# Optimization experiments

Measured on AMD Instinct MI355X. Metric: run time of the kernel, lower is better.

## Reference

```python
"""Hybrid streaming-encoder trunk: DEPTH layers of a Griffin-style parallel-branch block.

Each layer:
  h   = RMSNorm(x)
  one combined input projection h @ w_in, columns partitioned into
      [gMLP u | gMLP v | diff-attn q | diff-attn k | diff-attn v | conv B | conv C | conv x | 3 gates]
  branch A: chunked gMLP spatial gating (128-position blocks, lower-triangular W_s per head group)
  branch B: differential attention (two softmax maps per head, learned lambda), QK-norm, ALiBi,
            block-causal 64-frame chunk mask, swept over 128-query blocks with growing key prefix
  branch C: short gated conv  B * causal_dwconv3(C * x)
  each branch projected to D_MODEL, merged by per-channel sigmoid gates, one output projection, residual
  then RMSNorm -> squared-ReLU MLP (4*D_MODEL) -> residual.
Input x: (BATCH, SEQ, D_MODEL) float32. Output: (BATCH, SEQ, D_MODEL).
Per-layer parameters are stacked on a leading DEPTH axis.
"""
import math
import jax, jax.numpy as jnp
from jax import lax
import numpy as np

D_MODEL = 1024
BATCH = 4
SEQ = 4096
DEPTH = 2

CHUNK = 64
Q_BLOCK = 128
A_WIDTH = D_MODEL // 2
A_GROUPS = 4
A_GROUP_DIM = A_WIDTH // A_GROUPS
A_BLOCK = 128
B_HEADS = 4
B_HEAD_DIM = 64
B_V_DIM = 2 * B_HEAD_DIM
B_QK = B_HEADS * 2 * B_HEAD_DIM
B_VW = B_HEADS * B_V_DIM
C_WIDTH = D_MODEL // 2
CONV_K = 3
N_BRANCH = 3
D_FF = 4 * D_MODEL
SPLIT_SIZES = [A_WIDTH, A_WIDTH, B_QK, B_QK, B_VW, C_WIDTH, C_WIDTH, C_WIDTH, N_BRANCH * D_MODEL]
N_IN = int(sum(SPLIT_SIZES))
SPLIT_IDX = [int(v) for v in np.cumsum(SPLIT_SIZES)[:-1]]
EPS = 1e-6


def rms_norm(x, w):
    xf = x.astype(jnp.float32)
    y = xf * lax.rsqrt(jnp.mean(xf * xf, axis=-1, keepdims=True) + EPS)
    return (y * w.astype(jnp.float32)).astype(x.dtype)


def alibi_slopes(n_heads):
    return 2.0 ** (-8.0 * jnp.arange(1, n_heads + 1, dtype=jnp.float32) / n_heads)


def gmlp_spatial_gating(a_u, a_v, vnorm_w, ws, bs):
    b, s, _ = a_u.shape
    u = jax.nn.gelu(a_u)
    v = rms_norm(jax.nn.gelu(a_v), vnorm_w)
    vb = v.reshape(b, s // A_BLOCK, A_BLOCK, A_GROUPS, A_GROUP_DIM)
    causal = jnp.tril(jnp.ones((A_BLOCK, A_BLOCK), dtype=ws.dtype))
    ws_c = ws * causal[None]
    sv = jnp.einsum('gts,bnsgc->bntgc', ws_c, vb) + bs.T[:, :, None]
    return u * sv.reshape(b, s, A_WIDTH)


def differential_attention(q, k, v, lam, slopes):
    s_len = q.shape[1]
    scale = B_HEAD_DIM ** -0.5
    outs = []
    for i in range(s_len // Q_BLOCK):
        kv_len = (i + 1) * Q_BLOCK
        q_blk = q[:, i * Q_BLOCK:kv_len]
        k_blk = k[:, :kv_len]
        v_blk = v[:, :kv_len]
        sc = jnp.einsum('bqhmd,bkhmd->bhmqk', q_blk, k_blk).astype(jnp.float32) * scale
        qpos = i * Q_BLOCK + jnp.arange(Q_BLOCK)
        kpos = jnp.arange(kv_len)
        dist = jnp.abs(qpos[:, None] - kpos[None, :]).astype(jnp.float32)
        bias = -slopes[:, None, None, None] * dist
        mask = (kpos[None, :] // CHUNK) <= (qpos[:, None] // CHUNK)
        p = jax.nn.softmax(jnp.where(mask, sc + bias, -jnp.inf), axis=-1)
        a = p[:, :, 0] - lam * p[:, :, 1]
        outs.append(jnp.einsum('bhqk,bkhe->bqhe', a.astype(v.dtype), v_blk))
    return jnp.concatenate(outs, axis=1)


def causal_depthwise_conv(z, w):
    kern = w.astype(z.dtype)[:, None, :]
    return lax.conv_general_dilated(z, kern, window_strides=(1,), padding=[(CONV_K - 1, 0)],
                                    dimension_numbers=('NWC', 'WIO', 'NWC'),
                                    feature_group_count=z.shape[-1])


def setup_inputs(seed: int = 0) -> dict:
    key = jax.random.key(seed)
    ks = jax.random.split(key, 24)
    L, D = DEPTH, D_MODEL
    nrm = lambda k, shape, sc: jax.random.normal(k, shape, jnp.float32) * sc
    tri = jnp.tril(jnp.ones((A_BLOCK, A_BLOCK), jnp.float32))
    return {
        "x": nrm(ks[0], (BATCH, SEQ, D), 1.0),
        "norm1_w": 1.0 + nrm(ks[1], (L, D), 0.02),
        "w_in": nrm(ks[2], (L, D, N_IN), D ** -0.5),
        "gate_b": nrm(ks[3], (L, N_BRANCH, D), 0.02),
        "a_vnorm_w": 1.0 + nrm(ks[4], (L, A_WIDTH), 0.02),
        "a_ws": nrm(ks[5], (L, A_GROUPS, A_BLOCK, A_BLOCK), 0.5 * A_BLOCK ** -0.5) * tri,
        "a_bs": 1.0 + nrm(ks[6], (L, A_GROUPS, A_BLOCK), 0.02),
        "b_qnorm_w": 1.0 + nrm(ks[7], (L, 2, B_HEAD_DIM), 0.02),
        "b_knorm_w": 1.0 + nrm(ks[8], (L, 2, B_HEAD_DIM), 0.02),
        "b_lam": nrm(ks[9], (L, 4, B_HEAD_DIM), 0.1),
        "b_subnorm_w": 1.0 + nrm(ks[10], (L, B_V_DIM), 0.02),
        "c_conv_w": nrm(ks[11], (L, CONV_K, C_WIDTH), CONV_K ** -0.5),
        "w_br_a": nrm(ks[12], (L, A_WIDTH, D), A_WIDTH ** -0.5),
        "w_br_b": nrm(ks[13], (L, B_VW, D), B_VW ** -0.5),
        "w_br_c": nrm(ks[14], (L, C_WIDTH, D), C_WIDTH ** -0.5),
        "w_out": nrm(ks[15], (L, D, D), D ** -0.5),
        "norm2_w": 1.0 + nrm(ks[16], (L, D), 0.02),
        "w_ff1": nrm(ks[17], (L, D, D_FF), D ** -0.5),
        "w_ff2": nrm(ks[18], (L, D_FF, D), D_FF ** -0.5),
    }


def reference(x, norm1_w, w_in, gate_b, a_vnorm_w, a_ws, a_bs, b_qnorm_w, b_knorm_w, b_lam,
              b_subnorm_w, c_conv_w, w_br_a, w_br_b, w_br_c, w_out, norm2_w, w_ff1, w_ff2):
    b, s, d = x.shape
    slopes = alibi_slopes(B_HEADS)
    for l in range(DEPTH):
        h = rms_norm(x, norm1_w[l])
        proj = h @ w_in[l]
        a_u, a_v, q, k, v, c_b, c_c, c_x, g_pre = jnp.split(proj, SPLIT_IDX, axis=-1)

        y_a = gmlp_spatial_gating(a_u, a_v, a_vnorm_w[l], a_ws[l], a_bs[l])

        q = rms_norm(q.reshape(b, s, B_HEADS, 2, B_HEAD_DIM), b_qnorm_w[l])
        k = rms_norm(k.reshape(b, s, B_HEADS, 2, B_HEAD_DIM), b_knorm_w[l])
        v = v.reshape(b, s, B_HEADS, B_V_DIM)
        lam_p = b_lam[l].astype(jnp.float32)
        lambda_init = 0.8 - 0.6 * math.exp(-0.3 * l)
        lam = (jnp.exp(jnp.sum(lam_p[0] * lam_p[1])) - jnp.exp(jnp.sum(lam_p[2] * lam_p[3]))
               + lambda_init)
        o = differential_attention(q, k, v, lam, slopes)
        o = rms_norm(o, b_subnorm_w[l]) * (1.0 - lambda_init)
        y_b = o.reshape(b, s, B_VW)

        y_c = c_b * causal_depthwise_conv(c_c * c_x, c_conv_w[l])

        gates = jax.nn.sigmoid((g_pre.reshape(b, s, N_BRANCH, d) + gate_b[l]).astype(jnp.float32)).astype(x.dtype)
        merged = (gates[:, :, 0] * (y_a @ w_br_a[l])
                  + gates[:, :, 1] * (y_b @ w_br_b[l])
                  + gates[:, :, 2] * (y_c @ w_br_c[l]))
        x = x + merged @ w_out[l]

        h2 = rms_norm(x, norm2_w[l])
        x = x + jnp.square(jax.nn.relu(h2 @ w_ff1[l])) @ w_ff2[l]
    return x
```

## Files before the change

### kernel.hip

```cpp
#include <hip/hip_runtime.h>
#include <hip/hip_cooperative_groups.h>
#include <cstdio>
#include <cstdint>
namespace cg = cooperative_groups;

#ifndef PROBE
#define PROBE 0
#endif
#ifndef MK_MULTI
#define MK_MULTI 0
#endif

namespace pg8 {
#define PG8_LAS __attribute__((address_space(3)))
typedef unsigned short bf16_t;
typedef short bf16x8 __attribute__((ext_vector_type(8)));
typedef float f32x4 __attribute__((ext_vector_type(4)));
typedef unsigned u32x4 __attribute__((ext_vector_type(4)));
typedef unsigned u32x2 __attribute__((ext_vector_type(2)));
constexpr int BM = 256, BK = 64, HALF = 128, HTB = HALF * BK * 2, STAGE_BYTES = 8 * HTB, NXCD = 8, WGM = 8;

__host__ __device__ __forceinline__ int lds_byte(int r, int c) { const int st = (r >> 4) * 2 + (c >> 5), rr = r & 15, cc = c & 31, ob = rr * 64 + cc * 2; return st * 1024 + (ob ^ (((ob >> 9) & 1) << 5)); }
__host__ __device__ __forceinline__ void stage_rc(int b, int& R, int& C) { const int st = b / 1024, sb = b % 1024, swz = sb ^ (((sb >> 9) & 1) << 5); R = (st >> 1) * 16 + swz / 64; C = (st & 1) * 32 + (swz % 64) / 2; }
__host__ __device__ __forceinline__ int perm32(int rho) { const int n = rho >> 4, i = rho & 15; return 8 * (i >> 2) + 4 * n + (i & 3); }
// ... 223 lines not shown
    return t + ((d >> 5) << 7) + (g << 5) + (d & 31);
}

struct EpiInProj {
    static constexpr bool PERM = true, ACCUM = false;
    bf16_t* PM; unsigned char* G8; const float* rowss; const float* gate_b; const float* qnw; const float* knw;
    __device__ __forceinline__ void operator()(f32x4 (&acc)[2][2][4][2], const pg8::Unit& u, int wr, int wc, int fr, int fq) const {
        const int row0 = u.pm * 256 + wr * 64 + fr;
        float rs[2][4];
#pragma unroll
        for (int ai = 0; ai < 2; ++ai)
#pragma unroll
            for (int m = 0; m < 4; ++m) rs[ai][m] = rsqrtf(rowss[row0 + ai * 128 + m * 16] * (1.f / DM) + EPS);
        const int pn = u.pn;
        if (pn < 4) {
            const int col0 = pn * 256 + wc * 32 + 8 * fq;
#pragma unroll
            for (int ai = 0; ai < 2; ++ai)
#pragma unroll
                for (int m = 0; m < 4; ++m) { bf16_t* rowp = PM + (size_t)(row0 + ai * 128 + m * 16) * NPM + col0; const float r = rs[ai][m];
#pragma unroll
                    for (int bj = 0; bj < 2; ++bj) { const f32x4 v0 = acc[ai][bj][m][0] * r, v1 = acc[ai][bj][m][1] * r; u32x4 w;
                        w.x = cvt_pk_bf16(gelu_tanh(v0[0]), gelu_tanh(v0[1])); w.y = cvt_pk_bf16(gelu_tanh(v0[2]), gelu_tanh(v0[3]));
                        w.z = cvt_pk_bf16(gelu_tanh(v1[0]), gelu_tanh(v1[1])); w.w = cvt_pk_bf16(gelu_tanh(v1[2]), gelu_tanh(v1[3]));
                        *(u32x4*)(rowp + bj * 128) = w; } }
        } else if (pn < 8) {
            const bool isq = pn < 6;
            const float* nw = (isq ? qnw : knw) + (wc & 1) * 64 + 8 * fq;
            const float extra = isq ? 0.125f * LOG2E : 1.f;
            float wv[2][8];
#pragma unroll
            for (int bj = 0; bj < 2; ++bj)
#pragma unroll
                for (int i = 0; i < 8; ++i) wv[bj][i] = nw[32 * bj + i] * extra;
            const int col0 = pn * 256 + 64 * wc + 8 * fq;
#pragma unroll
            for (int ai = 0; ai < 2; ++ai)
#pragma unroll
                for (int m = 0; m < 4; ++m) { bf16_t* rowp = PM + (size_t)(row0 + ai * 128 + m * 16) * NPM + col0; const float r = rs[ai][m];
                    f32x4 v[2][2]; float ss = 0.f;
#pragma unroll
                    for (int bj = 0; bj < 2; ++bj)
#pragma unroll
                        for (int n = 0; n < 2; ++n) { v[bj][n] = acc[ai][bj][m][n] * r; const f32x4 x = v[bj][n]; ss += (x[0] * x[0] + x[1] * x[1]) + (x[2] * x[2] + x[3] * x[3]); }
                    ss += __shfl_xor(ss, 16); ss += __shfl_xor(ss, 32);
                    const float rn = rsqrtf(ss * (1.f / 64.f) + EPS);
#pragma unroll
                    for (int bj = 0; bj < 2; ++bj) { const f32x4 v0 = v[bj][0] * rn, v1 = v[bj][1] * rn; u32x4 w;
                        w.x = cvt_pk_bf16(v0[0] * wv[bj][0], v0[1] * wv[bj][1]); w.y = cvt_pk_bf16(v0[2] * wv[bj][2], v0[3] * wv[bj][3]);
                        w.z = cvt_pk_bf16(v1[0] * wv[bj][4], v1[1] * wv[bj][5]); w.w = cvt_pk_bf16(v1[2] * wv[bj][6], v1[3] * wv[bj][7]);
                        *(u32x4*)(rowp + bj * 32) = w; } }
        } else if (pn < 16) {
            const int col0 = pn * 256 + wc * 32 + 8 * fq;
#pragma unroll
            for (int ai = 0; ai < 2; ++ai)
#pragma unroll
                for (int m = 0; m < 4; ++m) { bf16_t* rowp = PM + (size_t)(row0 + ai * 128 + m * 16) * NPM + col0; const float r = rs[ai][m];
#pragma unroll
                    for (int bj = 0; bj < 2; ++bj) { const f32x4 v0 = acc[ai][bj][m][0] * r, v1 = acc[ai][bj][m][1] * r; u32x4 w;
                        w.x = cvt_pk_bf16(v0[0], v0[1]); w.y = cvt_pk_bf16(v0[2], v0[3]); w.z = cvt_pk_bf16(v1[0], v1[1]); w.w = cvt_pk_bf16(v1[2], v1[3]);
                        *(u32x4*)(rowp + bj * 128) = w; } }
        } else {
            const int col0 = (pn - 16) * 256 + wc * 32 + 8 * fq;
            f32x4 bv[2][2];
#pragma unroll
            for (int bj = 0; bj < 2; ++bj)
#pragma unroll
                for (int n = 0; n < 2; ++n) bv[bj][n] = *(const f32x4*)(gate_b + col0 + bj * 128 + 4 * n);
#pragma unroll
            for (int ai = 0; ai < 2; ++ai)
#pragma unroll
                for (int m = 0; m < 4; ++m) { unsigned char* rowp = G8 + (size_t)(row0 + ai * 128 + m * 16) * NG + col0; const float r = rs[ai][m];
#pragma unroll
                    for (int bj = 0; bj < 2; ++bj) { unsigned q[8];
#pragma unroll
                        for (int n = 0; n < 2; ++n)
#pragma unroll
                            for (int e = 0; e < 4; ++e) { const float gx = sigmoidf(acc[ai][bj][m][n][e] * r + bv[bj][n][e]); q[4 * n + e] = (unsigned)__builtin_fminf(gx * 256.f, 255.f); }
                        u32x2 w; w.x = q[0] | (q[1] << 8) | (q[2] << 16) | (q[3] << 24); w.y = q[4] | (q[5] << 8) | (q[6] << 16) | (q[7] << 24);
                        *(u32x2*)(rowp + bj * 128) = w; } }
        }
    }
};

struct EpiBranch {
    static constexpr bool PERM = true, ACCUM = true;
    bf16_t* O; const unsigned char* G8;
    __device__ __forceinline__ void operator()(f32x4 (&acc)[2][2][4][2], const pg8::Unit& u, int wr, int wc, int fr, int fq) const {
        const int row0 = u.pm * 256 + wr * 64 + fr, col0 = u.pn * 256 + wc * 32 + 8 * fq, j = u.j;
#pragma unroll
        for (int ai = 0; ai < 2; ++ai)
#pragma unroll
            for (int m = 0; m < 4; ++m) { const size_t row = (size_t)(row0 + ai * 128 + m * 16);
#pragma unroll
                for (int bj = 0; bj < 2; ++bj) {
                    const u32x2 ga = *(const u32x2*)(G8 + row * NG + j * 1024 + col0 + bj * 128);
                    float f[8];
#pragma unroll
                    for (int e = 0; e < 4; ++e) { f[e] = g8f((ga.x >> (8 * e)) & 0xffu); f[4 + e] = g8f((ga.y >> (8 * e)) & 0xffu); }
                    if (j < 2) {
                        const u32x2 gb = *(const u32x2*)(G8 + row * NG + (j + 1) * 1024 + col0 + bj * 128);
#pragma unroll
                        for (int e = 0; e < 4; ++e) { f[e] *= __builtin_amdgcn_rcpf(g8f((gb.x >> (8 * e)) & 0xffu)); f[4 + e] *= __builtin_amdgcn_rcpf(g8f((gb.y >> (8 * e)) & 0xffu)); }
                    }
#pragma unroll
                    for (int e = 0; e < 4; ++e) { acc[ai][bj][m][0][e] *= f[e]; acc[ai][bj][m][1][e] *= f[4 + e]; }
                    if (j == 2) { const f32x4 v0 = acc[ai][bj][m][0], v1 = acc[ai][bj][m][1]; u32x4 w;
                        w.x = cvt_pk_bf16(v0[0], v0[1]); w.y = cvt_pk_bf16(v0[2], v0[3]); w.z = cvt_pk_bf16(v1[0], v1[1]); w.w = cvt_pk_bf16(v1[2], v1[3]);
                        *(u32x4*)(O + row * DM + col0 + bj * 128) = w; }
                } }
    }
};

struct EpiResid {
    static constexpr bool PERM = false, ACCUM = false;
    const float* xin; float* xout; bf16_t* xb; float* rowss;
    __device__ __forceinline__ void operator()(f32x4 (&acc)[2][2][4][2], const pg8::Unit& u, int wr, int wc, int fr, int fq) const {
        const int row0 = u.pm * 256 + wr * 64 + fr, col0 = u.pn * 256 + wc * 32 + 4 * fq;
#pragma unroll
        for (int ai = 0; ai < 2; ++ai)
#pragma unroll
            for (int m = 0; m < 4; ++m) { const int row = row0 + ai * 128 + m * 16; const size_t off = (size_t)row * DM + col0; float ss = 0.f;
#pragma unroll
                for (int bj = 0; bj < 2; ++bj)
#pragma unroll
                    for (int n = 0; n < 2; ++n) { const size_t o = off + bj * 128 + n * 16; const f32x4 x = *(const f32x4*)(xin + o) + acc[ai][bj][m][n];
                        *(f32x4*)(xout + o) = x;
                        if (xb) { u32x2 w; w.x = cvt_pk_bf16(x[0], x[1]); w.y = cvt_pk_bf16(x[2], x[3]); *(u32x2*)(xb + o) = w; ss += (x[0] * x[0] + x[1] * x[1]) + (x[2] * x[2] + x[3] * x[3]); } }
                if (xb) { ss += __shfl_xor(ss, 16); ss += __shfl_xor(ss, 32); if (fq == 0) atomicAdd(rowss + row, ss); } }
    }
};

struct EpiFF1 {
    static constexpr bool PERM = true, ACCUM = false;
    bf16_t* O; const float* rowss;
    __device__ __forceinline__ void operator()(f32x4 (&acc)[2][2][4][2], const pg8::Unit& u, int wr, int wc, int fr, int fq) const {
        const int row0 = u.pm * 256 + wr * 64 + fr, col0 = u.pn * 256 + wc * 32 + 8 * fq;
#pragma unroll
        for (int ai = 0; ai < 2; ++ai)
#pragma unroll
            for (int m = 0; m < 4; ++m) { const int row = row0 + ai * 128 + m * 16; const float r = rsqrtf(rowss[row] * (1.f / DM) + EPS); bf16_t* rowp = O + (size_t)row * FF + col0;
#pragma unroll
                for (int bj = 0; bj < 2; ++bj) { f32x4 v0 = acc[ai][bj][m][0] * r, v1 = acc[ai][bj][m][1] * r;
#pragma unroll
                    for (int e = 0; e < 4; ++e) { const float a = __builtin_fmaxf(v0[e], 0.f), b = __builtin_fmaxf(v1[e], 0.f); v0[e] = a * a; v1[e] = b * b; }
                    u32x4 w; w.x = cvt_pk_bf16(v0[0], v0[1]); w.y = cvt_pk_bf16(v0[2], v0[3]); w.z = cvt_pk_bf16(v1[0], v1[1]); w.w = cvt_pk_bf16(v1[2], v1[3]);
                    *(u32x4*)(rowp + bj * 128) = w; } }
    }
};

template <bool INPERM>
__device__ __forceinline__ void transpose_item(const float* W, const float* kscale, int K, int N, bf16_t* WT, LAS float* scr, int item, int lane) {
    const int nblk = N / 32, kb = item / nblk, nb = item % nblk, k0 = 64 * kb, n0 = 32 * nb;
#pragma unroll 8
    for (int i = 0; i < 32; ++i) { const int kk = 2 * i + (lane >> 5); float v = W[(size_t)(k0 + kk) * N + n0 + (lane & 31)]; if (kscale) v *= kscale[k0 + kk]; scr[kk * 33 + (lane & 31)] = v; }
    asm volatile("s_waitcnt lgkmcnt(0)" ::: "memory");
    const int c = lane & 7;
    const int r0 = INPERM ? inproj_phys(n0) : n0;
#pragma unroll
    for (int j = 0; j < 4; ++j) { const int n = (lane >> 3) + 8 * j; const LAS float* s = scr + (8 * c) * 33 + n;
        u32x4 o; o.x = cvt_pk_bf16(s[0 * 33], s[1 * 33]); o.y = cvt_pk_bf16(s[2 * 33], s[3 * 33]); o.z = cvt_pk_bf16(s[4 * 33], s[5 * 33]); o.w = cvt_pk_bf16(s[6 * 33], s[7 * 33]);
        *(u32x4*)(WT + (size_t)(r0 + n) * K + k0 + 8 * c) = o; }
    asm volatile("s_waitcnt lgkmcnt(0)" ::: "memory");
}
constexpr int IT_WIN = 16 * 224, IT_BR = 8 * 32, IT_OUT = 16 * 32, IT_F1 = 16 * 128, IT_F2 = 64 * 32;
__device__ __forceinline__ void convert_region_a(const Args& a, int l, LAS unsigned char* lds, int gw, int ngw, int wave, int lane) {
    LAS float* scr = (LAS float*)(lds + wave * 16384);
    unsigned char* ws = a.ws;
    constexpr int NIT = IT_WIN + 3 * IT_BR + IT_OUT;
    for (int it = gw; it < NIT; it += ngw) {
        int r = it;
        if (r < IT_WIN) { transpose_item<true>(a.in[2] + (size_t)l * DM * NIN, a.in[1] + l * DM, DM, NIN, (bf16_t*)(ws + WS_WIN), scr, r, lane); continue; } r -= IT_WIN;
        if (r < 3 * IT_BR) { const int j = r / IT_BR; transpose_item<false>(a.in[12 + j] + (size_t)l * 512 * DM, nullptr, 512, DM, (bf16_t*)(ws + WS_WBR + j * MiB), scr, r % IT_BR, lane); continue; } r -= 3 * IT_BR;
        transpose_item<false>(a.in[15] + (size_t)l * DM * DM, nullptr, DM, DM, (bf16_t*)(ws + WS_WOUT), scr, r, lane);
    }
}
__device__ __forceinline__ void convert_region_b(const Args& a, int l, LAS unsigned char* lds, int gw, int ngw, int wave, int lane) {
    LAS float* scr = (LAS float*)(lds + wave * 16384);
    unsigned char* ws = a.ws;
    constexpr int NIT = IT_F1 + IT_F2;
    for (int it = gw; it < NIT; it += ngw) {
        int r = it;
        if (r < IT_F1) { transpose_item<false>(a.in[17] + (size_t)l * DM * FF, a.in[16] + l * DM, DM, FF, (bf16_t*)(ws + WS_WF1), scr, r, lane); continue; } r -= IT_F1;
        transpose_item<false>(a.in[18] + (size_t)l * FF * DM, nullptr, FF, DM, (bf16_t*)(ws + WS_WF2), scr, r, lane);
    }
}

namespace att {
typedef short bf16x8 __attribute__((ext_vector_type(8)));
typedef short s16x4 __attribute__((ext_vector_type(4)));
typedef short v4i16_t __attribute__((ext_vector_type(4)));
typedef float f32x16 __attribute__((ext_vector_type(16)));
typedef float f32x2_t __attribute__((ext_vector_type(2))); typedef __bf16 bf16x2_t __attribute__((ext_vector_type(2)));
__device__ __forceinline__ unsigned cvtpk_s(float lo, float hi) { f32x2_t v = {lo, hi}; bf16x2_t b = __builtin_convertvector(v, bf16x2_t); return __builtin_bit_cast(unsigned, b); }
__device__ __forceinline__ s16x4 vtr(const LAS unsigned char* p) { return __builtin_bit_cast(s16x4, __builtin_amdgcn_ds_read_tr16_b64_v4i16((LAS v4i16_t*)p)); }
constexpr int KSTR = 144, VSTR = 320, KMAP = 64 * KSTR, V_OFF = 2 * KMAP, BUF = V_OFF + 64 * VSTR;
__device__ __forceinline__ bf16x8 pack8(const f32x16& p, int o) {
    u32x4 w; w.x = cvtpk_s(p[o], p[o + 1]); w.y = cvtpk_s(p[o + 2], p[o + 3]); w.z = cvtpk_s(p[o + 4], p[o + 5]); w.w = cvtpk_s(p[o + 6], p[o + 7]); return __builtin_bit_cast(bf16x8, w); }

__device__ __forceinline__ void attn_unit(bf16_t* PM, bf16_t* obase, int opitch, int b, int h, int qb, float lam, float post, const float* subw, LAS unsigned char* lds, int tid) {
    const int lane = tid & 63, wid = __builtin_amdgcn_readfirstlane(tid >> 6), r32 = lane & 31, hi = lane >> 5, m = wid >> 2, qs = wid & 3;
    const int qpos = 128 * qb + 32 * qs + r32;
    bf16_t* base = PM + (size_t)b * SEQ * NPM;
    bf16_t* qrow = base + (size_t)qpos * NPM + C_Q + h * 128;
    bf16_t* orow = obase + (size_t)(b * SEQ + qpos) * opitch + h * 128;
    bf16x8 qr[4];
#pragma unroll
    for (int d0 = 0; d0 < 4; ++d0) qr[d0] = *(const bf16x8*)(qrow + m * 64 + d0 * 16 + hi * 8);
    const int NT = 2 * (qb + 1), my_nt = (qs < 2) ? NT - 1 : NT;
    const float sl2 = __builtin_amdgcn_exp2f(-2.f * (float)(h + 1)) * LOG2E;
    const bf16_t* gk = base + (size_t)(tid >> 3) * NPM + C_K + h * 128 + (tid & 7) * 8;
    const bf16_t* gv = base + (size_t)(tid >> 4) * NPM + C_V + h * 128 + (tid & 15) * 8;
    const int lk = (tid >> 3) * KSTR + (tid & 7) * 16, lv = V_OFF + (tid >> 4) * VSTR + (tid & 15) * 16;
    u32x4 st0, st1, st2, st3;
#define ATT_LOAD(t) do { const size_t ro = (size_t)(t) * 64 * NPM; st0 = *(const u32x4*)(gk + ro); st1 = *(const u32x4*)(gk + ro + 64); st2 = *(const u32x4*)(gv + ro); st3 = *(const u32x4*)(gv + ro + (size_t)32 * NPM); } while (0)
#define ATT_STORE(bufp) do { *(LAS u32x4*)((bufp) + lk) = st0; *(LAS u32x4*)((bufp) + KMAP + lk) = st1; *(LAS u32x4*)((bufp) + lv) = st2; *(LAS u32x4*)((bufp) + lv + 32 * VSTR) = st3; } while (0)
    __syncthreads();
    ATT_LOAD(0); ATT_STORE(lds);
    __syncthreads();
    f32x16 OT[4];
#pragma unroll
    for (int eb = 0; eb < 4; ++eb)
#pragma unroll
        for (int r = 0; r < 16; ++r) OT[eb][r] = 0.f;
    float mrun = -1e30f, lsum = 0.f;
    for (int t = 0; t < NT; ++t) {
        LAS unsigned char* buf = lds + (t & 1) * BUF;
        if (t + 1 < NT) ATT_LOAD(t + 1);
        if (t < my_nt) {
            const LAS unsigned char* kp = buf + m * KMAP + r32 * KSTR + hi * 16;
            f32x16 p0, p1;
#pragma unroll
            for (int r = 0; r < 16; ++r) { p0[r] = 0.f; p1[r] = 0.f; }
#pragma unroll
            for (int d0 = 0; d0 < 4; ++d0) {
                const bf16x8 ka = *(const LAS bf16x8*)(kp + d0 * 32), kb2 = *(const LAS bf16x8*)(kp + 32 * KSTR + d0 * 32);
                p0 = __builtin_amdgcn_mfma_f32_32x32x16_bf16(ka, qr[d0], p0, 0, 0, 0);
                p1 = __builtin_amdgcn_mfma_f32_32x32x16_bf16(kb2, qr[d0], p1, 0, 0, 0);
            }
            const float dq = (float)(qpos - 64 * t - 4 * hi);
            float mt = -1e30f;
#pragma unroll
            for (int r = 0; r < 16; ++r) { const float c = (float)((r & 3) + 8 * (r >> 2));
                p0[r] = __builtin_fmaf(-sl2, __builtin_fabsf(dq - c), p0[r]); p1[r] = __builtin_fmaf(-sl2, __builtin_fabsf(dq - (c + 32.f)), p1[r]);
                mt = __builtin_fmaxf(mt, __builtin_fmaxf(p0[r], p1[r])); }
            mt = __builtin_fmaxf(mt, __shfl_xor(mt, 32));
            const float mnew = __builtin_fmaxf(mrun, mt);
            if (__any(mnew > mrun)) {
                const float alpha = __builtin_amdgcn_exp2f(mrun - mnew); lsum *= alpha;
#pragma unroll
                for (int eb = 0; eb < 4; ++eb)
#pragma unroll
                    for (int r = 0; r < 16; ++r) OT[eb][r] *= alpha;
                mrun = mnew;
            }
            float sacc = 0.f;
#pragma unroll
            for (int r = 0; r < 16; ++r) { p0[r] = __builtin_amdgcn_exp2f(p0[r] - mrun); p1[r] = __builtin_amdgcn_exp2f(p1[r] - mrun); sacc += p0[r] + p1[r]; }
            lsum += sacc;
            bf16x8 pf[4]; pf[0] = pack8(p0, 0); pf[1] = pack8(p0, 8); pf[2] = pack8(p1, 0); pf[3] = pack8(p1, 8);
            const LAS unsigned char* vp = buf + V_OFF + (4 * hi + ((lane & 15) >> 2)) * VSTR + ((lane >> 4) & 1) * 32 + (lane & 3) * 8;
#pragma unroll
            for (int s4 = 0; s4 < 4; ++s4)
#pragma unroll
                for (int eb = 0; eb < 4; ++eb) {
                    const s16x4 vlo = vtr(vp + (16 * s4) * VSTR + eb * 64), vhi = vtr(vp + (16 * s4 + 8) * VSTR + eb * 64);
                    const bf16x8 vf = (bf16x8){vlo[0], vlo[1], vlo[2], vlo[3], vhi[0], vhi[1], vhi[2], vhi[3]};
                    OT[eb] = __builtin_amdgcn_mfma_f32_32x32x16_bf16(vf, pf[s4], OT[eb], 0, 0, 0);
                }
        }
        if (t + 1 < NT) ATT_STORE(lds + ((t + 1) & 1) * BUF);
        __syncthreads();
    }
#undef ATT_LOAD
#undef ATT_STORE
    lsum += __shfl_xor(lsum, 32);
    const float inv = 1.f / lsum;
#pragma unroll
    for (int eb = 0; eb < 4; ++eb)
#pragma unroll
        for (int r = 0; r < 16; ++r) OT[eb][r] *= inv;
    LAS float* X = (LAS float*)(lds + qs * 16384) + lane;
    if (m == 1) {
#pragma unroll
        for (int eb = 0; eb < 4; ++eb)
#pragma unroll
            for (int r = 0; r < 16; ++r) X[(eb * 16 + r) * 64] = OT[eb][r];
    }
    __syncthreads();
    if (m == 0) {
        float ss = 0.f;
#pragma unroll
        for (int eb = 0; eb < 4; ++eb)
#pragma unroll
            for (int r = 0; r < 16; ++r) { const float o = OT[eb][r] - lam * X[(eb * 16 + r) * 64]; OT[eb][r] = o; ss += o * o; }
        ss += __shfl_xor(ss, 32);
        const float rn = rsqrtf(ss * (1.f / 128.f) + EPS) * post;
#pragma unroll
        for (int eb = 0; eb < 4; ++eb)
#pragma unroll
            for (int rg = 0; rg < 4; ++rg) { const int e = 32 * eb + 8 * rg + 4 * hi; const f32x4 w4 = *(const f32x4*)(subw + e);
                u32x2 w; w.x = cvtpk_s(OT[eb][4 * rg] * rn * w4[0], OT[eb][4 * rg + 1] * rn * w4[1]); w.y = cvtpk_s(OT[eb][4 * rg + 2] * rn * w4[2], OT[eb][4 * rg + 3] * rn * w4[3]);
                *(u32x2*)(orow + e) = w; }
    }
}
}

__device__ __forceinline__ void gmlp_unit(bf16_t* PM, bf16_t* obase, int opitch, const float* vnw, const float* ws_g, const float* bs_g, int rowbase, int g, LAS unsigned char* lds, int tid) {
    constexpr int VSTR = 320, WSTR = 272, W_OFF = 128 * VSTR;
    const int lane = tid & 63, wid = __builtin_amdgcn_readfirstlane(tid >> 6), r32 = lane & 31, hi = lane >> 5;
    __syncthreads();
    {
        const int row = tid >> 2, part = tid & 3;
        const bf16_t* rp = PM + (size_t)(rowbase + row) * NPM + C_AV;
        float ss = 0.f;
#pragma unroll
        for (int i = 0; i < 16; ++i) { const u32x4 w = *(const u32x4*)(rp + part * 128 + i * 8);
            const float a0 = bf_lo(w.x), a1 = bf_hi(w.x), a2 = bf_lo(w.y), a3 = bf_hi(w.y), a4 = bf_lo(w.z), a5 = bf_hi(w.z), a6 = bf_lo(w.w), a7 = bf_hi(w.w);
            ss += (a0 * a0 + a1 * a1) + (a2 * a2 + a3 * a3) + (a4 * a4 + a5 * a5) + (a6 * a6 + a7 * a7); }
        ss += __shfl_xor(ss, 1); ss += __shfl_xor(ss, 2);
        const float r = rsqrtf(ss * (1.f / 512.f) + EPS);
        const int c0 = part * 32;
#pragma unroll
        for (int i = 0; i < 4; ++i) { const u32x4 w = *(const u32x4*)(rp + g * 128 + c0 + i * 8); const float* nw = vnw + g * 128 + c0 + i * 8;
            const f32x4 n0 = *(const f32x4*)nw, n1 = *(const f32x4*)(nw + 4); u32x4 o;
            o.x = att::cvtpk_s(bf_lo(w.x) * r * n0[0], bf_hi(w.x) * r * n0[1]); o.y = att::cvtpk_s(bf_lo(w.y) * r * n0[2], bf_hi(w.y) * r * n0[3]);
            o.z = att::cvtpk_s(bf_lo(w.z) * r * n1[0], bf_hi(w.z) * r * n1[1]); o.w = att::cvtpk_s(bf_lo(w.w) * r * n1[2], bf_hi(w.w) * r * n1[3]);
            *(LAS u32x4*)(lds + row * VSTR + (c0 + i * 8) * 2) = o; }
#pragma unroll
        for (int i = 0; i < 4; ++i) { const int e8 = (i * 512 + tid) * 8, t = e8 >> 7, s0 = e8 & 127; f32x4 a = *(const f32x4*)(ws_g + e8), b = *(const f32x4*)(ws_g + e8 + 4);
#pragma unroll
            for (int e = 0; e < 4; ++e) { if (s0 + e > t) a[e] = 0.f; if (s0 + 4 + e > t) b[e] = 0.f; }
            u32x4 o; o.x = att::cvtpk_s(a[0], a[1]); o.y = att::cvtpk_s(a[2], a[3]); o.z = att::cvtpk_s(b[0], b[1]); o.w = att::cvtpk_s(b[2], b[3]);
            *(LAS u32x4*)(lds + W_OFF + t * WSTR + s0 * 2) = o; }
    }
    __syncthreads();
    const int cb = wid & 3;
    const LAS unsigned char* vp = lds + (8 * hi + ((lane & 15) >> 2)) * VSTR + (32 * cb + 16 * ((lane >> 4) & 1) + 4 * (lane & 3)) * 2;
#pragma unroll
    for (int pass = 0; pass < 2; ++pass) {
        const int tb = pass == 0 ? (wid >> 2) : 3 - (wid >> 2);
        att::f32x16 acc;
#pragma unroll
        for (int r = 0; r < 16; ++r) acc[r] = 0.f;
        const LAS unsigned char* wp = lds + W_OFF + (32 * tb + r32) * WSTR + hi * 16;
        const int nk = 2 * (tb + 1);
        for (int kk = 0; kk < nk; ++kk) {
            const att::s16x4 vlo = att::vtr(vp + (16 * kk) * VSTR), vhi = att::vtr(vp + (16 * kk + 4) * VSTR);
            const att::bf16x8 A = (att::bf16x8){vlo[0], vlo[1], vlo[2], vlo[3], vhi[0], vhi[1], vhi[2], vhi[3]};
            const att::bf16x8 B = *(const LAS att::bf16x8*)(wp + kk * 32);
            acc = __builtin_amdgcn_mfma_f32_32x32x16_bf16(A, B, acc, 0, 0, 0);
        }
        const int t = 32 * tb + r32; const float bsv = bs_g[t];
#pragma unroll
        for (int rg = 0; rg < 4; ++rg) { const int c = 32 * cb + 8 * rg + 4 * hi;
            const u32x2 uu = *(const u32x2*)(PM + (size_t)(rowbase + t) * NPM + C_AU + g * 128 + c);
            u32x2 o; o.x = att::cvtpk_s(bf_lo(uu.x) * (acc[4 * rg] + bsv), bf_hi(uu.x) * (acc[4 * rg + 1] + bsv)); o.y = att::cvtpk_s(bf_lo(uu.y) * (acc[4 * rg + 2] + bsv), bf_hi(uu.y) * (acc[4 * rg + 3] + bsv));
            *(u32x2*)(obase + (size_t)(rowbase + t) * opitch + g * 128 + c) = o; }
    }
}

__device__ __forceinline__ void conv_items(bf16_t* PM, const float* cw, int gtid, int gthreads) {
    for (int idx = gtid; idx < M * 64; idx += gthreads) {
        const int row = idx >> 6, c0 = (idx & 63) * 8, spos = row & (SEQ - 1);
        bf16_t* rp = PM + (size_t)row * NPM;
        float z[3][8];
#pragma unroll
        for (int j = 0; j < 3; ++j) { const int dt = 2 - j;
            if (spos >= dt) { const u32x4 a = *(const u32x4*)(rp - (size_t)dt * NPM + C_CC + c0), b = *(const u32x4*)(rp - (size_t)dt * NPM + C_CX + c0);
                z[j][0] = bf_lo(a.x) * bf_lo(b.x); z[j][1] = bf_hi(a.x) * bf_hi(b.x); z[j][2] = bf_lo(a.y) * bf_lo(b.y); z[j][3] = bf_hi(a.y) * bf_hi(b.y);
                z[j][4] = bf_lo(a.z) * bf_lo(b.z); z[j][5] = bf_hi(a.z) * bf_hi(b.z); z[j][6] = bf_lo(a.w) * bf_lo(b.w); z[j][7] = bf_hi(a.w) * bf_hi(b.w);
            } else {
#pragma unroll
                for (int e = 0; e < 8; ++e) z[j][e] = 0.f; } }
        const u32x4 cb = *(const u32x4*)(rp + C_CB + c0);
        float y[8];
#pragma unroll
        for (int e = 0; e < 8; ++e) y[e] = cw[c0 + e] * z[0][e] + cw[512 + c0 + e] * z[1][e] + cw[1024 + c0 + e] * z[2][e];
        u32x4 w; w.x = cvt_pk_bf16(bf_lo(cb.x) * y[0], bf_hi(cb.x) * y[1]); w.y = cvt_pk_bf16(bf_lo(cb.y) * y[2], bf_hi(cb.y) * y[3]);
        w.z = cvt_pk_bf16(bf_lo(cb.z) * y[4], bf_hi(cb.z) * y[5]); w.w = cvt_pk_bf16(bf_lo(cb.w) * y[6], bf_hi(cb.w) * y[7]);
        *(u32x4*)(rp + C_CB + c0) = w;
    }
}

constexpr int N_PHASES = 1 + 6 * DEPTH;
__global__ void __launch_bounds__(NWAVES * 64, 2) fwd_kernel(Args args) {
    extern __shared__ __attribute__((aligned(16))) unsigned char lds_raw[];
    LAS unsigned char* lds = (LAS unsigned char*)lds_raw;
    const int G = gridDim.x, bx = blockIdx.x, ngw = G * NWAVES, gthreads = G * NWAVES * 64;
#define TIDS() int tid_ = threadIdx.x; asm volatile("" : "+v"(tid_)); const int tid = tid_, lane = tid & 63, wave = __builtin_amdgcn_readfirstlane(tid >> 6), gw = bx * NWAVES + wave, gtid = bx * (NWAVES * 64) + tid; (void)lane; (void)gw; (void)gtid
    unsigned char* ws = args.ws;
    float* ROWSS = (float*)(ws + WS_CTL);
    bf16_t* XB = (bf16_t*)(ws + WS_XB); bf16_t* PM = (bf16_t*)(ws + WS_PM); bf16_t* XBM = (bf16_t*)(ws + WS_PM); bf16_t* HB = (bf16_t*)(ws + WS_HB);
    unsigned char* G8 = ws + WS_G8;
    const int lo = args.ph_lo, hi = args.ph_hi;
#if !MK_MULTI
    cg::grid_group grid = cg::this_grid();
    volatile LAS unsigned* bst = (volatile LAS unsigned*)(lds + RING_BYTES + 512);
    if (threadIdx.x < 2) bst[threadIdx.x] = 0u;
    __syncthreads();
    const XcdBarrier xbar = xcd_barrier_post((unsigned*)(ws + WS_BAR), bst);
#define SEAM(ph) do { if ((ph) + 1 < hi) { if ((ph) == 0) grid.sync(); else xcd_barrier(xbar); if (PROBE == 6) { xcd_barrier(xbar); xcd_barrier(xbar); } } } while (0)
#else
#define SEAM(ph) do { } while (0)
#endif
#define IN(k) (lo <= (k) && (k) < hi)

    if (IN(0)) {
        TIDS();
        for (int rep = 0; rep < (PROBE == 1 ? 2 : 1); ++rep) {
        convert_region_a(args, 0, lds, gw, ngw, wave, lane);
        convert_region_b(args, 0, lds, gw, ngw, wave, lane); }
        const float* x = args.in[0];
        for (int r = gw; r < M; r += ngw) {
            const f32x4* xr = (const f32x4*)(x + (size_t)r * DM) + lane; u32x2* o = (u32x2*)(XB + (size_t)r * DM) + lane; float s = 0.f;
#pragma unroll
            for (int j = 0; j < 4; ++j) { const f32x4 v = xr[64 * j]; s += (v[0] * v[0] + v[1] * v[1]) + (v[2] * v[2] + v[3] * v[3]); u32x2 w; w.x = cvt_pk_bf16(v[0], v[1]); w.y = cvt_pk_bf16(v[2], v[3]); o[64 * j] = w; }
            s = wave_sum(s); if (lane == 0) ROWSS[r] = s;
        }
        SEAM(0);
    }
    for (int l = 0; l < DEPTH; ++l) {
        const int pb = 1 + 6 * l;
        const float* xres_in = (l == 0) ? args.in[0] : args.out;
        if (IN(pb + 0)) {
            pg8::Gemm g{XB, (const bf16_t*)(ws + WS_WIN), DM, DM, 0, 0, 0}; pg8::StaticOrder S; S.init(M, NIN, G, bx);
            EpiInProj E{PM, G8, ROWSS + (size_t)(2 * l) * M, args.in[3] + l * NG, args.in[7] + l * 128, args.in[8] + l * 128};
            pg8::gemm_phase<EpiInProj, pg8::StaticOrder>(lds, g, S, E);
#if PROBE == 2
            pg8::gemm_phase<EpiInProj, pg8::StaticOrder>(lds, g, S, E);
#endif
            SEAM(pb + 0);
        }
        if (IN(pb + 1)) {
            TIDS();
            if (l == 1) convert_region_b(args, 1, lds, gw, ngw, wave, lane);
            const float* lp = args.in[9] + l * 256;
            const float sa = wave_sum(lp[lane] * lp[64 + lane]), sb = wave_sum(lp[128 + lane] * lp[192 + lane]);
            const float lam_init = 0.8f - 0.6f * expf(-0.3f * (float)l);
            const float lam = expf(sa) - expf(sb) + lam_init;
#if PROBE == 4
            for (int pi = bx; pi < 256; pi += G) { const int bh = pi >> 4, sq = pi & 15;
                att::attn_unit(PM, XB, DM, bh >> 2, bh & 3, 31 - sq, lam, 1.f - lam_init, args.in[10] + l * 128, lds, tid);
                att::attn_unit(PM, XB, DM, bh >> 2, bh & 3, sq, lam, 1.f - lam_init, args.in[10] + l * 128, lds, tid); }
#endif
            for (int pi = bx; pi < 256; pi += G) { const int bh = pi >> 4, sq = pi & 15;
                att::attn_unit(PM, PM + C_Q, NPM, bh >> 2, bh & 3, 31 - sq, lam, 1.f - lam_init, args.in[10] + l * 128, lds, tid);
                att::attn_unit(PM, PM + C_Q, NPM, bh >> 2, bh & 3, sq, lam, 1.f - lam_init, args.in[10] + l * 128, lds, tid); }
#if PROBE == 5
            for (int uu = bx; uu < 512; uu += G) { const int g4 = uu & 3, blk = uu >> 2;
                gmlp_unit(PM, XB, DM, args.in[4] + l * 512, args.in[5] + (size_t)(l * 4 + g4) * 16384, args.in[6] + (l * 4 + g4) * 128, blk * 128, g4, lds, tid); }
#endif
            for (int uu = bx; uu < 512; uu += G) { const int g4 = uu & 3, blk = uu >> 2;
                gmlp_unit(PM, PM + C_AU, NPM, args.in[4] + l * 512, args.in[5] + (size_t)(l * 4 + g4) * 16384, args.in[6] + (l * 4 + g4) * 128, blk * 128, g4, lds, tid); }
            conv_items(PM, args.in[11] + l * 1536, gtid, gthreads);
            SEAM(pb + 1);
        }
        if (IN(pb + 2)) {
            pg8::Gemm g{PM + C_AU, (const bf16_t*)(ws + WS_WBR), NPM, 512, (size_t)(C_Q - C_AU) * 2, (size_t)(C_CB - C_AU) * 2, MiB}; pg8::StaticOrder S; S.init(M, DM, G, bx, 3);
            EpiBranch E{XB, G8};
            pg8::gemm_phase<EpiBranch, pg8::StaticOrder>(lds, g, S, E);
#if PROBE == 7
            pg8::gemm_phase<EpiBranch, pg8::StaticOrder>(lds, g, S, E);
#endif
            SEAM(pb + 2);
        }
        if (IN(pb + 3)) {
            pg8::Gemm g{XB, (const bf16_t*)(ws + WS_WOUT), DM, DM, 0, 0, 0}; pg8::StaticOrder S; S.init(M, DM, G, bx);
            EpiResid E{xres_in, args.out, XBM, ROWSS + (size_t)(2 * l + 1) * M};
            pg8::gemm_phase<EpiResid, pg8::StaticOrder>(lds, g, S, E);
            SEAM(pb + 3);
        }
        if (IN(pb + 4)) {
            if (l == 0) { TIDS(); convert_region_a(args, 1, lds, gw, ngw, wave, lane); }
            __syncthreads();
            pg8::Gemm g{XBM, (const bf16_t*)(ws + WS_WF1), DM, DM, 0, 0, 0}; pg8::StaticOrder S; S.init(M, FF, G, bx);
            EpiFF1 E{HB, ROWSS + (size_t)(2 * l + 1) * M};
            pg8::gemm_phase<EpiFF1, pg8::StaticOrder>(lds, g, S, E);
#if PROBE == 3
            pg8::gemm_phase<EpiFF1, pg8::StaticOrder>(lds, g, S, E);
#endif
            SEAM(pb + 4);
        }
        if (IN(pb + 5)) {
            pg8::Gemm g{HB, (const bf16_t*)(ws + WS_WF2), FF, FF, 0, 0, 0}; pg8::StaticOrder S; S.init(M, DM, G, bx);
            EpiResid E{args.out, args.out, (l + 1 < DEPTH) ? XB : nullptr, ROWSS + (size_t)(2 * l + 2 < 4 ? 2 * l + 2 : 0) * M};
            pg8::gemm_phase<EpiResid, pg8::StaticOrder>(lds, g, S, E);
            SEAM(pb + 5);
        }
    }
#undef IN
#undef SEAM
}

extern "C" void kernel_launch(void* const* d_in, const int* in_sizes, int n_in, void* d_out, int out_size, void* d_ws, size_t ws_size, hipStream_t stream) {
    static int grid = 0;
    if (grid == 0) {
        if (n_in != 19 || in_sizes[0] != M * DM || out_size != M * DM || ws_size < WS_END) { fprintf(stderr, "kernel_launch: unexpected shapes / workspace (%d inputs, ws %zu)\n", n_in, ws_size); grid = -1; return; }
        int dev = 0, cus = 0, per_cu = 0;
        if (hipGetDevice(&dev) != hipSuccess || hipDeviceGetAttribute(&cus, hipDeviceAttributeMultiprocessorCount, dev) != hipSuccess) { grid = -1; return; }
        if (hipFuncSetAttribute((const void*)fwd_kernel, hipFuncAttributeMaxDynamicSharedMemorySize, LDS_BYTES) != hipSuccess) { fprintf(stderr, "kernel_launch: hipFuncSetAttribute failed\n"); grid = -1; return; }
        if (hipOccupancyMaxActiveBlocksPerMultiprocessor(&per_cu, (const void*)fwd_kernel, NWAVES * 64, LDS_BYTES) != hipSuccess || per_cu < 1) { fprintf(stderr, "kernel_launch: occupancy query says %d blocks per CU\n", per_cu); grid = -1; return; }
        grid = cus;
    }
    if (grid < 0) return;
    (void)hipMemsetAsync((char*)d_ws + WS_CTL, 0, CTL_BYTES, stream);
    Args a{};
    for (int i = 0; i < 19; ++i) a.in[i] = (const float*)d_in[i];
    a.out = (float*)d_out; a.ws = (unsigned char*)d_ws;
#if MK_MULTI
    for (int p = 0; p < N_PHASES; ++p) { a.ph_lo = p; a.ph_hi = p + 1; hipLaunchKernelGGL(fwd_kernel, dim3(grid), dim3(NWAVES * 64), LDS_BYTES, stream, a); }
#else
    a.ph_lo = 0; a.ph_hi = N_PHASES;
    void* kargs[] = {&a};
    hipError_t e = hipLaunchCooperativeKernel((const void*)fwd_kernel, dim3(grid), dim3(NWAVES * 64), kargs, LDS_BYTES, stream);
    if (e != hipSuccess) fprintf(stderr, "kernel_launch: cooperative launch failed: %s (grid %d)\n", hipGetErrorString(e), grid);
#endif
}
```

Before: 1.900 ms.

## Restructure attention softmax with lazy rescaling, prefetch K/V, and simplify seams

```diff
diff --git a/kernel.hip b/kernel.hip
--- a/kernel.hip
+++ b/kernel.hip
@@ -399,8 +399,14 @@
 template <bool INPERM>
 __device__ __forceinline__ void transpose_item(const float* W, const float* kscale, int K, int N, bf16_t* WT, LAS float* scr, int item, int lane) {
     const int nblk = N / 32, kb = item / nblk, nb = item % nblk, k0 = 64 * kb, n0 = 32 * nb;
-#pragma unroll 8
-    for (int i = 0; i < 32; ++i) { const int kk = 2 * i + (lane >> 5); float v = W[(size_t)(k0 + kk) * N + n0 + (lane & 31)]; if (kscale) v *= kscale[k0 + kk]; scr[kk * 33 + (lane & 31)] = v; }
+    float v[32];
+#pragma unroll
+    for (int i = 0; i < 32; ++i) { const int kk = 2 * i + (lane >> 5); v[i] = W[(size_t)(k0 + kk) * N + n0 + (lane & 31)]; }
+    if (kscale) {
+#pragma unroll
+        for (int i = 0; i < 32; ++i) v[i] *= kscale[k0 + 2 * i + (lane >> 5)]; }
+#pragma unroll
+    for (int i = 0; i < 32; ++i) { const int kk = 2 * i + (lane >> 5); scr[kk * 33 + (lane & 31)] = v[i]; }
     asm volatile("s_waitcnt lgkmcnt(0)" ::: "memory");
     const int c = lane & 7;
     const int r0 = INPERM ? inproj_phys(n0) : n0;
@@ -445,7 +451,8 @@
 __device__ __forceinline__ bf16x8 pack8(const f32x16& p, int o) {
     u32x4 w; w.x = cvtpk_s(p[o], p[o + 1]); w.y = cvtpk_s(p[o + 2], p[o + 3]); w.z = cvtpk_s(p[o + 4], p[o + 5]); w.w = cvtpk_s(p[o + 6], p[o + 7]); return __builtin_bit_cast(bf16x8, w); }
 
-__device__ __forceinline__ void attn_unit(bf16_t* PM, bf16_t* obase, int opitch, int b, int h, int qb, float lam, float post, const float* subw, LAS unsigned char* lds, int tid) {
+__device__ __forceinline__ void attn_unit(bf16_t* PM, bf16_t* obase, int opitch, int b, int h, int qb, float lam, float post, const float* subw, LAS unsigned char* lds, int tid_in) {
+    int tid = tid_in; asm volatile("" : "+v"(tid));
     const int lane = tid & 63, wid = __builtin_amdgcn_readfirstlane(tid >> 6), r32 = lane & 31, hi = lane >> 5, m = wid >> 2, qs = wid & 3;
     const int qpos = 128 * qb + 32 * qs + r32;
     bf16_t* base = PM + (size_t)b * SEQ * NPM;
@@ -470,51 +477,66 @@
     for (int eb = 0; eb < 4; ++eb)
 #pragma unroll
         for (int r = 0; r < 16; ++r) OT[eb][r] = 0.f;
-    float mrun = -1e30f, lsum = 0.f;
+    float mref = 0.f, lsum = 0.f;
+    const float s64 = 64.f * sl2;
+    const float s32 = 32.f * sl2;
+    f32x16 ci0;
+#pragma unroll
+    for (int r = 0; r < 16; ++r) ci0[r] = sl2 * (float)(4 * hi + (r & 3) + 8 * (r >> 2));
     for (int t = 0; t < NT; ++t) {
         LAS unsigned char* buf = lds + (t & 1) * BUF;
         if (t + 1 < NT) ATT_LOAD(t + 1);
         if (t < my_nt) {
             const LAS unsigned char* kp = buf + m * KMAP + r32 * KSTR + hi * 16;
-            f32x16 p0, p1;
-#pragma unroll
-            for (int r = 0; r < 16; ++r) { p0[r] = 0.f; p1[r] = 0.f; }
+            f32x16 p0 = ci0, p1 = ci0 + s32;
+            if (t == my_nt - 1) {
+                int hid = hi; asm volatile("" : "+v"(hid));
+                const float qf = (float)qpos, k0 = (float)(64 * t + 4 * hid), cadd = sl2 * qf - mref;
+#pragma unroll
+                for (int r = 0; r < 16; ++r) { const float kf = k0 + (float)((r & 3) + 8 * (r >> 2));
+                    p0[r] = __builtin_fmaf(-sl2, __builtin_fabsf(qf - kf), cadd); p1[r] = __builtin_fmaf(-sl2, __builtin_fabsf(qf - (kf + 32.f)), cadd); }
+            }
+            bf16x8 ka[4], kb2[4];
+#pragma unroll
+            for (int d0 = 0; d0 < 4; ++d0) { ka[d0] = *(const LAS bf16x8*)(kp + d0 * 32); kb2[d0] = *(const LAS bf16x8*)(kp + 32 * KSTR + d0 * 32); }
 #pragma unroll
             for (int d0 = 0; d0 < 4; ++d0) {
-                const bf16x8 ka = *(const LAS bf16x8*)(kp + d0 * 32), kb2 = *(const LAS bf16x8*)(kp + 32 * KSTR + d0 * 32);
-                p0 = __builtin_amdgcn_mfma_f32_32x32x16_bf16(ka, qr[d0], p0, 0, 0, 0);
-                p1 = __builtin_amdgcn_mfma_f32_32x32x16_bf16(kb2, qr[d0], p1, 0, 0, 0);
+                p0 = __builtin_amdgcn_mfma_f32_32x32x16_bf16(ka[d0], qr[d0], p0, 0, 0, 0);
+                p1 = __builtin_amdgcn_mfma_f32_32x32x16_bf16(kb2[d0], qr[d0], p1, 0, 0, 0);
             }
-            const float dq = (float)(qpos - 64 * t - 4 * hi);
-            float mt = -1e30f;
-#pragma unroll
-            for (int r = 0; r < 16; ++r) { const float c = (float)((r & 3) + 8 * (r >> 2));
-                p0[r] = __builtin_fmaf(-sl2, __builtin_fabsf(dq - c), p0[r]); p1[r] = __builtin_fmaf(-sl2, __builtin_fabsf(dq - (c + 32.f)), p1[r]);
-                mt = __builtin_fmaxf(mt, __builtin_fmaxf(p0[r], p1[r])); }
+            const LAS unsigned char* vp = buf + V_OFF + (4 * hi + ((lane & 15) >> 2)) * VSTR + ((lane >> 4) & 1) * 32 + (lane & 3) * 8;
+            s16x4 vlo[2][4], vhi[2][4];
+#pragma unroll
+            for (int eb = 0; eb < 4; ++eb) { vlo[0][eb] = vtr(vp + eb * 64); vhi[0][eb] = vtr(vp + 8 * VSTR + eb * 64); }
+            float mt = __builtin_fmaxf(p0[0], p1[0]);
+#pragma unroll
+            for (int r = 1; r < 16; ++r) mt = __builtin_fmaxf(__builtin_fmaxf(mt, p0[r]), p1[r]);
             mt = __builtin_fmaxf(mt, __shfl_xor(mt, 32));
-            const float mnew = __builtin_fmaxf(mrun, mt);
-            if (__any(mnew > mrun)) {
-                const float alpha = __builtin_amdgcn_exp2f(mrun - mnew); lsum *= alpha;
-#pragma unroll
-                for (int eb = 0; eb < 4; ++eb)
-#pragma unroll
-                    for (int r = 0; r < 16; ++r) OT[eb][r] *= alpha;
-                mrun = mnew;
+            if (__any(mt > 8.f)) {
+                const float dl = __builtin_fmaxf(mt, 0.f), f = __builtin_amdgcn_exp2f(-dl);
+                mref += dl; lsum *= f; p0 -= dl; p1 -= dl; ci0 -= dl;
+#pragma unroll
+                for (int eb = 0; eb < 4; ++eb) OT[eb] *= f;
             }
             float sacc = 0.f;
 #pragma unroll
-            for (int r = 0; r < 16; ++r) { p0[r] = __builtin_amdgcn_exp2f(p0[r] - mrun); p1[r] = __builtin_amdgcn_exp2f(p1[r] - mrun); sacc += p0[r] + p1[r]; }
+            for (int r = 0; r < 16; ++r) { p0[r] = __builtin_amdgcn_exp2f(p0[r]); p1[r] = __builtin_amdgcn_exp2f(p1[r]); sacc += p0[r] + p1[r]; }
             lsum += sacc;
+            ci0 += s64;
             bf16x8 pf[4]; pf[0] = pack8(p0, 0); pf[1] = pack8(p0, 8); pf[2] = pack8(p1, 0); pf[3] = pack8(p1, 8);
-            const LAS unsigned char* vp = buf + V_OFF + (4 * hi + ((lane & 15) >> 2)) * VSTR + ((lane >> 4) & 1) * 32 + (lane & 3) * 8;
-#pragma unroll
-            for (int s4 = 0; s4 < 4; ++s4)
+#pragma unroll
+            for (int s4 = 0; s4 < 4; ++s4) {
+                if (s4 < 3) {
+#pragma unroll
+                    for (int eb = 0; eb < 4; ++eb) { vlo[(s4 + 1) & 1][eb] = vtr(vp + (16 * (s4 + 1)) * VSTR + eb * 64); vhi[(s4 + 1) & 1][eb] = vtr(vp + (16 * (s4 + 1) + 8) * VSTR + eb * 64); }
+                }
 #pragma unroll
                 for (int eb = 0; eb < 4; ++eb) {
-                    const s16x4 vlo = vtr(vp + (16 * s4) * VSTR + eb * 64), vhi = vtr(vp + (16 * s4 + 8) * VSTR + eb * 64);
-                    const bf16x8 vf = (bf16x8){vlo[0], vlo[1], vlo[2], vlo[3], vhi[0], vhi[1], vhi[2], vhi[3]};
+                    const s16x4 a = vlo[s4 & 1][eb], c = vhi[s4 & 1][eb];
+                    const bf16x8 vf = (bf16x8){a[0], a[1], a[2], a[3], c[0], c[1], c[2], c[3]};
                     OT[eb] = __builtin_amdgcn_mfma_f32_32x32x16_bf16(vf, pf[s4], OT[eb], 0, 0, 0);
                 }
+            }
         }
         if (t + 1 < NT) ATT_STORE(lds + ((t + 1) & 1) * BUF);
         __syncthreads();
@@ -527,7 +549,8 @@
     for (int eb = 0; eb < 4; ++eb)
 #pragma unroll
         for (int r = 0; r < 16; ++r) OT[eb][r] *= inv;
-    LAS float* X = (LAS float*)(lds + qs * 16384) + lane;
+    int hif = hi, lanef = lane; asm volatile("" : "+v"(hif), "+v"(lanef));
+    LAS float* X = (LAS float*)(lds + qs * 16384) + lanef;
     if (m == 1) {
 #pragma unroll
         for (int eb = 0; eb < 4; ++eb)
@@ -538,15 +561,17 @@
     if (m == 0) {
         float ss = 0.f;
 #pragma unroll
-        for (int eb = 0; eb < 4; ++eb)
-#pragma unroll
-            for (int r = 0; r < 16; ++r) { const float o = OT[eb][r] - lam * X[(eb * 16 + r) * 64]; OT[eb][r] = o; ss += o * o; }
+        for (int eb = 0; eb < 4; ++eb) {
+            __builtin_amdgcn_sched_barrier(0);
+#pragma unroll
+            for (int r = 0; r < 16; ++r) { const float o = OT[eb][r] - lam * X[(eb * 16 + r) * 64]; OT[eb][r] = o; ss += o * o; } }
+        __builtin_amdgcn_sched_barrier(0);
         ss += __shfl_xor(ss, 32);
         const float rn = rsqrtf(ss * (1.f / 128.f) + EPS) * post;
 #pragma unroll
         for (int eb = 0; eb < 4; ++eb)
 #pragma unroll
-            for (int rg = 0; rg < 4; ++rg) { const int e = 32 * eb + 8 * rg + 4 * hi; const f32x4 w4 = *(const f32x4*)(subw + e);
+            for (int rg = 0; rg < 4; ++rg) { const int e = 32 * eb + 8 * rg + 4 * hif; const f32x4 w4 = *(const f32x4*)(subw + e);
                 u32x2 w; w.x = cvtpk_s(OT[eb][4 * rg] * rn * w4[0], OT[eb][4 * rg + 1] * rn * w4[1]); w.y = cvtpk_s(OT[eb][4 * rg + 2] * rn * w4[2], OT[eb][4 * rg + 3] * rn * w4[3]);
                 *(u32x2*)(orow + e) = w; }
     }
@@ -607,7 +632,7 @@
     }
 }
 
-__device__ __forceinline__ void conv_items(bf16_t* PM, const float* cw, int gtid, int gthreads) {
+__device__ __forceinline__ void conv_items(bf16_t* PM, bf16_t* obase, int opitch, const float* cw, int gtid, int gthreads) {
     for (int idx = gtid; idx < M * 64; idx += gthreads) {
         const int row = idx >> 6, c0 = (idx & 63) * 8, spos = row & (SEQ - 1);
         bf16_t* rp = PM + (size_t)row * NPM;
@@ -626,7 +651,7 @@
         for (int e = 0; e < 8; ++e) y[e] = cw[c0 + e] * z[0][e] + cw[512 + c0 + e] * z[1][e] + cw[1024 + c0 + e] * z[2][e];
         u32x4 w; w.x = cvt_pk_bf16(bf_lo(cb.x) * y[0], bf_hi(cb.x) * y[1]); w.y = cvt_pk_bf16(bf_lo(cb.y) * y[2], bf_hi(cb.y) * y[3]);
         w.z = cvt_pk_bf16(bf_lo(cb.z) * y[4], bf_hi(cb.z) * y[5]); w.w = cvt_pk_bf16(bf_lo(cb.w) * y[6], bf_hi(cb.w) * y[7]);
-        *(u32x4*)(rp + C_CB + c0) = w;
+        *(u32x4*)(obase + (size_t)row * opitch + c0) = w;
     }
 }
 
@@ -647,7 +672,7 @@
     if (threadIdx.x < 2) bst[threadIdx.x] = 0u;
     __syncthreads();
     const XcdBarrier xbar = xcd_barrier_post((unsigned*)(ws + WS_BAR), bst);
-#define SEAM(ph) do { if ((ph) + 1 < hi) { if ((ph) == 0) grid.sync(); else xcd_barrier(xbar); if (PROBE == 6) { xcd_barrier(xbar); xcd_barrier(xbar); } } } while (0)
+#define SEAM(ph) do { if ((ph) + 1 < hi) { if (hi > 1000) grid.sync();   xcd_barrier(xbar); if (PROBE == 6) { xcd_barrier(xbar); xcd_barrier(xbar); } } } while (0)
 #else
 #define SEAM(ph) do { } while (0)
 #endif
@@ -700,7 +725,10 @@
 #endif
             for (int uu = bx; uu < 512; uu += G) { const int g4 = uu & 3, blk = uu >> 2;
                 gmlp_unit(PM, PM + C_AU, NPM, args.in[4] + l * 512, args.in[5] + (size_t)(l * 4 + g4) * 16384, args.in[6] + (l * 4 + g4) * 128, blk * 128, g4, lds, tid); }
-            conv_items(PM, args.in[11] + l * 1536, gtid, gthreads);
+#if PROBE == 8
+            conv_items(PM, XB, DM, args.in[11] + l * 1536, gtid, gthreads);
+#endif
+            conv_items(PM, PM + C_CB, NPM, args.in[11] + l * 1536, gtid, gthreads);
             SEAM(pb + 1);
         }
         if (IN(pb + 2)) {
@@ -715,6 +743,9 @@
         if (IN(pb + 3)) {
             pg8::Gemm g{XB, (const bf16_t*)(ws + WS_WOUT), DM, DM, 0, 0, 0}; pg8::StaticOrder S; S.init(M, DM, G, bx);
             EpiResid E{xres_in, args.out, XBM, ROWSS + (size_t)(2 * l + 1) * M};
+#if PROBE == 9
+            { EpiResid E2{args.in[0], (float*)(ws + WS_HB), nullptr, nullptr}; pg8::gemm_phase<EpiResid, pg8::StaticOrder>(lds, g, S, E2); }
+#endif
             pg8::gemm_phase<EpiResid, pg8::StaticOrder>(lds, g, S, E);
             SEAM(pb + 3);
         }
```

Result: faster. 1.736 ms (-8.6%).
